# Optimization experiments

Hardware: AMD Instinct MI355X
Metric: run time of the kernel (lower is better)

## Reference

```python
import math
import jax, jax.numpy as jnp
from jax import lax

D_MODEL = 1024
BATCH = 16
SEQ = 256
DEPTH = 4
DEC_BATCH = 2
DEC_SEQ = 1024

GRID_W = 64
EPS = 1e-6
D_FF = 2816
N_MOD = 9
N_EVEN = (DEPTH + 1) // 2
N_ODD = DEPTH // 2
POOL_SIZES = (2, 4, 8, 16)
POOL_GROUPS = 4
POOL_CH = 64
A_W = POOL_GROUPS * POOL_CH
DN_HEADS = 6
DN_DK = 128
DN_DV = 128
DN_CONV = 3
DN_CHUNK = 64
QK_W = DN_HEADS * DN_DK
B_W = DN_HEADS * DN_DV
CONV_CH = 2 * QK_W + B_W
P_EVEN = A_W + CONV_CH + B_W + 4 * DN_HEADS
O_EVEN = A_W + B_W
SGU_CHUNK = 128
SGU_HEADS = 6
SGU_CH = 128
C_W = SGU_HEADS * SGU_CH
FN_GROUPS = 4
FN_CH = 64
F_W = FN_GROUPS * FN_CH
P_ODD = 2 * C_W + F_W
O_ODD = C_W + F_W


F32 = jnp.float32


def _rms_norm(x, w):
    xf = x.astype(F32)
    y = xf * lax.rsqrt(jnp.mean(xf * xf, axis=-1, keepdims=True) + EPS)
    return (y * w.astype(F32)).astype(x.dtype)


def _modulate(h, shift, scale):
    return h * (1 + scale) + shift


def _swiglu(h, w_gate, w_up, w_down):
    return (jax.nn.silu(h @ w_gate) * (h @ w_up)) @ w_down


def _l2norm(x):
    return x * lax.rsqrt(jnp.sum(x * x, axis=-1, keepdims=True) + EPS)


def _grid_pos_embed(n_tok, dtype):
    rows = n_tok // GRID_W
    r = jnp.broadcast_to(jnp.arange(rows, dtype=F32)[:, None], (rows, GRID_W)).reshape(-1)
    col = jnp.broadcast_to(jnp.arange(GRID_W, dtype=F32)[None, :], (rows, GRID_W)).reshape(-1)
    quarter = D_MODEL // 4
    freq = jnp.exp(-math.log(10000.0) * jnp.arange(quarter, dtype=F32) / quarter)

    def emb(p):
        ang = p[:, None] * freq[None, :]
        return jnp.concatenate([jnp.sin(ang), jnp.cos(ang)], axis=-1)

    return jnp.concatenate([emb(r), emb(col)], axis=-1).astype(dtype)


def _pool_mixer(p, w, scale):
    bn, n, _ = p.shape
    pf = p.astype(F32).reshape(bn, n, POOL_GROUPS, POOL_CH)
    csum = jnp.concatenate([jnp.zeros_like(pf[:, :1]), jnp.cumsum(pf, axis=1)], axis=1)
    t = jnp.arange(n)
    outs = []
    for gi, size in enumerate(POOL_SIZES):
        lo = jnp.clip(t - size // 2, 0, n)
        hi = jnp.clip(t + size // 2, 0, n)
        cnt = (hi - lo).astype(F32)[None, :, None]
        cg = csum[:, :, gi]
        outs.append((cg[:, hi] - cg[:, lo]) / cnt - pf[:, :, gi])
    d = jnp.stack(outs, axis=2)
    y = jnp.einsum('blgc,gce->blge', d, w.astype(F32)).reshape(bn, n, A_W)
    return (y * scale.astype(F32)).astype(p.dtype)


def _short_conv(x, w):
    n = x.shape[1]
    pad = DN_CONV // 2
    xp = jnp.pad(x, ((0, 0), (pad, pad), (0, 0)))
    y = xp[:, 0:n] * w[0]
    for tap in range(1, DN_CONV):
        y = y + xp[:, tap:tap + n] * w[tap]
    return y


def _gated_delta_chunked(q, k, v, g, beta, s0):
    bn, n, nh, dk = q.shape
    dv = v.shape[-1]
    nc = n // DN_CHUNK
    cs = DN_CHUNK

    def chunks(t):
        t = t.reshape((bn, nc, cs, nh) + t.shape[3:])
        return jnp.moveaxis(t, 3, 1)

    q, k, v, g, beta = (chunks(t) for t in (q, k, v, g, beta))
    q = q * (dk ** -0.5)
    gc = jnp.cumsum(g, axis=-1)
    idx = jnp.arange(cs)
    lower = idx[:, None] >= idx[None, :]
    strict = idx[:, None] > idx[None, :]
    decay = jnp.exp(jnp.where(lower, gc[..., :, None] - gc[..., None, :], -jnp.inf))
    kb = k * beta[..., None]
    m = jnp.where(strict, jnp.einsum('bhnik,bhnjk->bhnij', kb, k) * decay, 0.0)
    eye = jnp.eye(cs, dtype=F32)
    tinv = lax.linalg.triangular_solve(eye + m, jnp.broadcast_to(eye, m.shape),
                                       left_side=True, lower=True)
    u = tinv @ (v * beta[..., None])
    w = tinv @ (kb * jnp.exp(gc)[..., None])
    a_intra = jnp.einsum('bhnik,bhnjk->bhnij', q, k) * decay
    q_dec = q * jnp.exp(gc)[..., None]
    k_dec = k * jnp.exp(gc[..., -1:] - gc)[..., None]
    g_last = jnp.exp(gc[..., -1])

    def step(s, inp):
        q_i, k_i, u_i, w_i, a_i, gl_i = inp
        v_new = u_i - w_i @ s
        o = q_i @ s + a_i @ v_new
        s = s * gl_i[..., None, None] + jnp.einsum('bhck,bhcv->bhkv', k_i, v_new)
        return s, o

    xs = tuple(jnp.moveaxis(t, 2, 0) for t in (q_dec, k_dec, u, w, a_intra, g_last))
    s_final, o = lax.scan(step, s0, xs)
    o = jnp.moveaxis(jnp.moveaxis(o, 0, 2), 1, 3).reshape(bn, n, nh, dv)
    return o, s_final


def _deltanet_mixer(qkv, z, b_f, b_b, a_f, a_b, conv_w, a_log, dt_bias, norm_w, s0):
    bn, n, _ = qkv.shape
    hq = jax.nn.silu(_short_conv(qkv.astype(F32), conv_w.astype(F32)))
    q, k, v = jnp.split(hq, [QK_W, 2 * QK_W], axis=-1)
    q = _l2norm(q.reshape(bn, n, DN_HEADS, DN_DK))
    k = _l2norm(k.reshape(bn, n, DN_HEADS, DN_DK))
    v = v.reshape(bn, n, DN_HEADS, DN_DV)
    a_log = a_log.astype(F32)
    dt_bias = dt_bias.astype(F32)
    s0 = s0.astype(F32)
    g_f = -jnp.exp(a_log[0]) * jax.nn.softplus(a_f.astype(F32) + dt_bias[0])
    g_b = -jnp.exp(a_log[1]) * jax.nn.softplus(a_b.astype(F32) + dt_bias[1])
    beta_f = jax.nn.sigmoid(b_f.astype(F32))
    beta_b = jax.nn.sigmoid(b_b.astype(F32))
    o_f, s_f = _gated_delta_chunked(q, k, v, g_f, beta_f, s0[:, 0])
    rev = lambda t: jnp.flip(t, axis=1)
    o_b, s_b = _gated_delta_chunked(rev(q), rev(k), rev(v), rev(g_b), rev(beta_b), s0[:, 1])
    o = o_f + rev(o_b)
    o = o * lax.rsqrt(jnp.mean(o * o, axis=-1, keepdims=True) + EPS) * norm_w.astype(F32)
    o = o * jax.nn.silu(z.astype(F32).reshape(bn, n, DN_HEADS, DN_DV))
    return o.reshape(bn, n, B_W).astype(qkv.dtype), jnp.stack([s_f, s_b], axis=1)


def _sgu_mixer(uv, norm_w, w_s, b_s):
    bn, n, _ = uv.shape
    u, v = jnp.split(jax.nn.gelu(uv), 2, axis=-1)
    vf = v.astype(F32)
    mu = jnp.mean(vf, axis=-1, keepdims=True)
    var = jnp.mean(jnp.square(vf - mu), axis=-1, keepdims=True)
    vn = (vf - mu) * lax.rsqrt(var + EPS) * norm_w.astype(F32)
    vn = vn.reshape(bn, n // SGU_CHUNK, SGU_CHUNK, SGU_HEADS, SGU_CH)
    mixed = jnp.einsum('hps,bnshc->bnphc', w_s.astype(F32), vn) + b_s.astype(F32).T[:, :, None]
    return u * mixed.reshape(bn, n, C_W).astype(u.dtype)


def _fourier_mixer(f, w):
    bn, n, _ = f.shape
    ff = f.astype(F32).reshape(bn, n, FN_GROUPS, FN_CH)
    spec = jnp.fft.fft2(ff, axes=(1, 3), norm='ortho').real
    y = jnp.einsum('blgc,gce->blge', spec, w.astype(F32)).reshape(bn, n, F_W)
    return y.astype(f.dtype)


def _trunk(x, cond, init_state, ffn1_norm, ffn1_w_gate, ffn1_w_up, ffn1_w_down, mix_norm,
           ffn2_norm, ffn2_w_gate, ffn2_w_up, ffn2_w_down, ada_w, ada_b, ev_w_in, ev_w_out,
           pool_w, pool_scale, dn_conv_w, dn_a_log, dn_dt_bias, dn_norm_w, od_w_in, od_w_out,
           sgu_norm, sgu_w, sgu_b, fnet_w, final_norm):
    ev_splits = [A_W, A_W + CONV_CH, A_W + CONV_CH + B_W, A_W + CONV_CH + B_W + DN_HEADS,
                 A_W + CONV_CH + B_W + 2 * DN_HEADS, A_W + CONV_CH + B_W + 3 * DN_HEADS]
    final_states = []
    for l in range(DEPTH):
        mod = (jax.nn.silu(cond) @ ada_w[l] + ada_b[l])[:, None, :]
        sh1, sc1, g1, sh2, sc2, g2, sh3, sc3, g3 = jnp.split(mod, N_MOD, axis=-1)
        h = _modulate(_rms_norm(x, ffn1_norm[l]), sh1, sc1)
        x = x + 0.5 * g1 * _swiglu(h, ffn1_w_gate[l], ffn1_w_up[l], ffn1_w_down[l])
        h = _modulate(_rms_norm(x, mix_norm[l]), sh2, sc2)
        if l % 2 == 0:
            e = l // 2
            p_a, qkv, z, b_f, b_b, a_f, a_b = jnp.split(h @ ev_w_in[e], ev_splits, axis=-1)
            y_a = _pool_mixer(p_a, pool_w[e], pool_scale[e])
            y_b, s_fin = _deltanet_mixer(qkv, z, b_f, b_b, a_f, a_b, dn_conv_w[e], dn_a_log[e],
                                         dn_dt_bias[e], dn_norm_w[e], init_state[:, e])
            final_states.append(s_fin)
            mix = jnp.concatenate([y_a, y_b], axis=-1) @ ev_w_out[e]
        else:
            j = l // 2
            uv, f = jnp.split(h @ od_w_in[j], [2 * C_W], axis=-1)
            y_c = _sgu_mixer(uv, sgu_norm[j], sgu_w[j], sgu_b[j])
            y_d = _fourier_mixer(f, fnet_w[j])
            mix = jnp.concatenate([y_c, y_d], axis=-1) @ od_w_out[j]
        x = x + g2 * mix
        h = _modulate(_rms_norm(x, ffn2_norm[l]), sh3, sc3)
        x = x + 0.5 * g3 * _swiglu(h, ffn2_w_gate[l], ffn2_w_up[l], ffn2_w_down[l])
    return _rms_norm(x, final_norm), jnp.stack(final_states, axis=1)


def setup_inputs(seed: int = 0) -> dict:
    key = jax.random.key(seed)
    ks = iter(jax.random.split(key, 40))

    def nrm(shape, scale):
        return jax.random.normal(next(ks), shape, F32) * scale

    def gain(shape):
        return 1.0 + 0.02 * jax.random.normal(next(ks), shape, F32)

    d = D_MODEL
    a_log = jnp.log(jax.random.uniform(next(ks), (N_EVEN, 2, DN_HEADS), F32, 1.0, 16.0))
    dt = jnp.exp(jax.random.uniform(next(ks), (N_EVEN, 2, DN_HEADS), F32)
                 * (math.log(0.1) - math.log(0.001)) + math.log(0.001))
    dt_bias = dt + jnp.log(-jnp.expm1(-dt))
    return {
        'x_prompt': nrm((BATCH, SEQ, d), 1.0),
        'x_sample': nrm((DEC_BATCH, DEC_SEQ, d), 1.0),
        'state_delta': nrm((DEC_BATCH, N_EVEN, 2, DN_HEADS, DN_DK, DN_DV), DN_DK ** -0.5),
        'c': nrm((DEC_BATCH, d), 1.0),
        'c_ctx': nrm((d,), 1.0),
        'ffn1_norm': gain((DEPTH, d)),
        'ffn1_w_gate': nrm((DEPTH, d, D_FF), d ** -0.5),
        'ffn1_w_up': nrm((DEPTH, d, D_FF), d ** -0.5),
        'ffn1_w_down': nrm((DEPTH, D_FF, d), D_FF ** -0.5),
        'mix_norm': gain((DEPTH, d)),
        'ffn2_norm': gain((DEPTH, d)),
        'ffn2_w_gate': nrm((DEPTH, d, D_FF), d ** -0.5),
        'ffn2_w_up': nrm((DEPTH, d, D_FF), d ** -0.5),
        'ffn2_w_down': nrm((DEPTH, D_FF, d), D_FF ** -0.5),
        'ada_w': nrm((DEPTH, d, N_MOD * d), 0.5 * d ** -0.5),
        'ada_b': nrm((DEPTH, N_MOD * d), 0.02),
        'ev_w_in': nrm((N_EVEN, d, P_EVEN), d ** -0.5),
        'ev_w_out': nrm((N_EVEN, O_EVEN, d), O_EVEN ** -0.5),
        'pool_w': nrm((N_EVEN, POOL_GROUPS, POOL_CH, POOL_CH), POOL_CH ** -0.5),
        'pool_scale': gain((N_EVEN, A_W)),
        'dn_conv_w': nrm((N_EVEN, DN_CONV, CONV_CH), DN_CONV ** -0.5),
        'dn_a_log': a_log,
        'dn_dt_bias': dt_bias,
        'dn_norm_w': gain((N_EVEN, DN_DV)),
        'od_w_in': nrm((N_ODD, d, P_ODD), d ** -0.5),
        'od_w_out': nrm((N_ODD, O_ODD, d), O_ODD ** -0.5),
# ... rest of the reference not shown
```

## Files before the change

### kernel.hip

```cpp
#include <hip/hip_runtime.h>
#include <cstdio>
#include <cstdint>

#ifndef ONE_LAUNCH
#define ONE_LAUNCH 1
#endif

#define GAS __attribute__((address_space(1)))
#define LAS __attribute__((address_space(3)))
#define CAS __attribute__((address_space(4)))
typedef unsigned short bf16;
typedef float f32x4 __attribute__((ext_vector_type(4)));
typedef float f32x2 __attribute__((ext_vector_type(2)));
typedef short bf16x8 __attribute__((ext_vector_type(8)));
typedef unsigned u32x4 __attribute__((ext_vector_type(4)));
typedef unsigned u32x2 __attribute__((ext_vector_type(2)));

constexpr int D = 1024, NCTX = 4096, NLAT = 2048, M = 6144, FF = 2816, DEPTH = 4;
constexpr int CTX_B = 16, CTX_L = 256, LAT_B = 2, LAT_L = 1024;
constexpr int NUP = 2 * FF;
constexpr int P_EVEN = 3352, P_EVEN_PAD = 3584, P_ODD = 1792;
constexpr int LDP = 3584;
constexpr int NH = 6, DK = 128;
constexpr float EPS = 1e-6f;
// ... 106 lines not shown
        }
    }
    __syncthreads();
}

struct Args { const float* in[31]; float* out; unsigned char* ws; int ph_lo, ph_hi; };
enum { I_XP = 0, I_XS, I_STATE, I_C, I_CCTX, I_F1N, I_F1G, I_F1U, I_F1D, I_MIXN, I_F2N, I_F2G, I_F2U, I_F2D, I_ADAW, I_ADAB, I_EVIN, I_EVOUT,
       I_POOLW, I_POOLS, I_CONVW, I_ALOG, I_DTB, I_DNNW, I_ODIN, I_ODOUT, I_SGUN, I_SGUW, I_SGUB, I_FNETW, I_FINN };

struct Frame {
    LAS unsigned char* lds;
    int tid, lane, wave, vcu, G;
    const CAS Args* a;
};

#define DS_READ128(dst, addr) asm volatile("ds_read_b128 %0, %1" : "=v"(dst) : "v"((unsigned)(addr)))
__device__ __forceinline__ void lgkm_wait(int n) {
    switch (n) { case 0: asm volatile("s_waitcnt lgkmcnt(0)" ::: "memory"); break; case 1: asm volatile("s_waitcnt lgkmcnt(1)" ::: "memory"); break;
                 case 2: asm volatile("s_waitcnt lgkmcnt(2)" ::: "memory"); break; default: asm volatile("s_waitcnt lgkmcnt(3)" ::: "memory"); break; }
}
__device__ __forceinline__ void vm_wait(int n) {
    switch (n) { case 0: asm volatile("s_waitcnt vmcnt(0)" ::: "memory"); break; case 4: asm volatile("s_waitcnt vmcnt(4)" ::: "memory"); break;
                 case 5: asm volatile("s_waitcnt vmcnt(5)" ::: "memory"); break; case 6: asm volatile("s_waitcnt vmcnt(6)" ::: "memory"); break;
                 case 7: asm volatile("s_waitcnt vmcnt(7)" ::: "memory"); break; case 8: asm volatile("s_waitcnt vmcnt(8)" ::: "memory"); break;
                 case 9: asm volatile("s_waitcnt vmcnt(9)" ::: "memory"); break; default: asm volatile("s_waitcnt vmcnt(0)" ::: "memory"); break; }
}
template <int NFRAG, class Epi>
__device__ __forceinline__ void gemm_tile(LAS unsigned char* lds, const int tid, const bf16* A, const bf16* Bt, int K, int row0, int col0, const Epi& E) {
    constexpr int BN = 32 * NFRAG, NPB = BN / 8, A_BYTES = 192 * 128, B_BYTES = BN * 128, STAGE = A_BYTES + B_BYTES, NBI = (NPB + 7) / 8;
    constexpr int NS = (3 * STAGE <= LDS_MAIN) ? 3 : 2;
    static_assert(NS * STAGE <= LDS_MAIN, "LDS");
    const int lane = tid & 63, wid = __builtin_amdgcn_readfirstlane(tid >> 6), wm = wid >> 1, wn = wid & 1, fr = lane & 15, fq = lane >> 4;
    const int r = lane >> 3, slot = lane & 7;
    const int srow = wid * 8 + r;
    const int chunk = slot ^ ((srow >> 1) & 7);
    const char* gA = (const char*)(A + (size_t)(row0 + srow) * K) + chunk * 16;
    const char* gB = (const char*)(Bt + (size_t)(col0 + srow) * K) + chunk * 16;
    const size_t pstep = (size_t)64 * K * 2;
    const int nt = K / 64;
    const int nbw = (NPB - wid + 7) / 8;
    const unsigned ldsb = (unsigned)(uintptr_t)lds;
    const int rowA0 = wm * 48 + fr, rowB0 = wn * NFRAG * 16 + fr;
    int offA[2], offB[2];
#pragma unroll
    for (int kk = 0; kk < 2; ++kk) {
        offA[kk] = rowA0 * 128 + (((kk * 4 + fq) ^ ((rowA0 >> 1) & 7)) << 4);
        offB[kk] = A_BYTES + rowB0 * 128 + (((kk * 4 + fq) ^ ((rowB0 >> 1) & 7)) << 4);
    }
    f32x4 acc[3][NFRAG];
#pragma unroll
    for (int i = 0; i < 3; ++i)
#pragma unroll
        for (int j = 0; j < NFRAG; ++j) acc[i][j] = (f32x4){0.f, 0.f, 0.f, 0.f};

#define GEMM_STAGE(buf, t) do { LAS unsigned char* sA_ = lds + (buf) * STAGE + wid * 1024; \
        _Pragma("unroll") for (int i_ = 0; i_ < 3; ++i_) \
            __builtin_amdgcn_global_load_lds((const unsigned*)(gA + i_ * pstep + (size_t)(t) * 128), (LAS unsigned*)(sA_ + i_ * 8192), 16, 0, 0); \
        _Pragma("unroll") for (int i_ = 0; i_ < NBI; ++i_) if (wid + 8 * i_ < NPB) \
            __builtin_amdgcn_global_load_lds((const unsigned*)(gB + i_ * pstep + (size_t)(t) * 128), (LAS unsigned*)(sA_ + A_BYTES + i_ * 8192), 16, 0, 0); } while (0)

    GEMM_STAGE(0, 0);
    if (NS == 3) GEMM_STAGE(1, 1);
    int sbuf = 0;
    for (int t = 0; t < nt; ++t) {
        if (NS == 3) {
            if (t + 1 < nt) { if (nbw == NBI) vm_wait(3 + NBI); else vm_wait(3 + NBI - 1); } else vm_wait(0);
            __builtin_amdgcn_s_barrier();
            if (t + 2 < nt) { const int nb_ = (sbuf >= 1) ? sbuf - 1 : 2; GEMM_STAGE(nb_, t + 2); }
        } else {
            asm volatile("s_waitcnt vmcnt(0)" ::: "memory");
            __syncthreads();
            if (t + 1 < nt) GEMM_STAGE((t + 1) & 1, t + 1);
        }
        {
            const unsigned sbo = (unsigned)sbuf * STAGE;
            const unsigned aA0 = ldsb + sbo + offA[0], aA1 = ldsb + sbo + offA[1], aB0 = ldsb + sbo + offB[0], aB1 = ldsb + sbo + offB[1];
            bf16x8 af[2][3], bq[4];
#pragma unroll
            for (int mf = 0; mf < 3; ++mf) { DS_READ128(af[0][mf], aA0 + mf * 2048); }
#pragma unroll
            for (int mf = 0; mf < 3; ++mf) { DS_READ128(af[1][mf], aA1 + mf * 2048); }
            constexpr int TOT = 2 * NFRAG;
#pragma unroll
            for (int f = 0; f < 3; ++f) { DS_READ128(bq[f], aB0 + f * 2048); }
#pragma unroll
            for (int f = 0; f < TOT; ++f) {
                if (f + 3 < TOT) { const int g = f + 3; DS_READ128(bq[g & 3], ((g >= NFRAG) ? aB1 + (g - NFRAG) * 2048 : aB0 + g * 2048)); }
                const int outstanding = (f + 3 < TOT) ? 3 : (TOT - 1 - f);
                lgkm_wait(outstanding);
                asm volatile("" : "+v"(bq[f & 3]));
                __builtin_amdgcn_sched_barrier(0);
                const int kk = (f >= NFRAG) ? 1 : 0, nf = f - kk * NFRAG;
#pragma unroll
                for (int mf = 0; mf < 3; ++mf) acc[mf][nf] = __builtin_amdgcn_mfma_f32_16x16x32_bf16(bq[f & 3], af[kk][mf], acc[mf][nf], 0, 0, 0);
            }
        }
        sbuf = (sbuf + 1 == NS) ? 0 : sbuf + 1;
    }
#undef GEMM_STAGE
    __syncthreads();
    E.stage((LAS float*)lds, tid, row0, col0, BN);
    __syncthreads();
    E.template operator()<NFRAG>(acc, row0 + wm * 48 + fr, col0 + wn * NFRAG * 16 + fq * 4, fq, (const LAS float*)lds, wm * 48 + fr, wn * NFRAG * 16 + fq * 4);
    asm volatile("s_waitcnt vmcnt(0)" ::: "memory");
    __syncthreads();
}

struct Pre { const float* ss; const float* bias; };
__device__ __forceinline__ void pre_stage(const Pre& p, LAS float* sc, int tid, int row0, int col0, int BN) {
    if (tid < 192) sc[tid] = rsq_f(p.ss[row0 + tid] * (1.f / D) + EPS);
    for (int i = tid; i < 3 * BN; i += 512) { const int c = i / BN, j = i - c * BN; sc[256 + i] = p.bias[c * NBMAX + col0 + j]; }
}
struct EpiUp {
    bf16* H; Pre pre;
    __device__ __forceinline__ void stage(LAS float* sc, int tid, int row0, int col0, int BN) const { pre_stage(pre, sc, tid, row0, col0, BN); }
    template <int NFRAG> __device__ __forceinline__ void operator()(f32x4 (&acc)[3][NFRAG], int row, int colq, int, const LAS float* sc, int lrow, int lcol) const {
#pragma unroll
        for (int mf = 0; mf < 3; ++mf) {
            const int rr = row + mf * 16; const float rs = sc[lrow + mf * 16];
            const LAS float* bp = sc + 256 + cond_of_row(rr) * (32 * NFRAG) + lcol;
#pragma unroll
            for (int nf = 0; nf < NFRAG; ++nf) {
                const f32x4 v = acc[mf][nf] * rs + *(const LAS f32x4*)(bp + nf * 16);
                *(unsigned*)(H + (size_t)rr * FF + ((colq + nf * 16) >> 1)) = pk2(silu_f(v[0]) * v[2], silu_f(v[1]) * v[3]);
            }
        }
    }
};
struct EpiRes {
    float* X; const float* mod; int layer, gidx; float scale;
    bf16* XS; float* ssn; const float* nwn; int ln, wn;
    __device__ __forceinline__ void stage(LAS float* sc, int tid, int, int col0, int BN) const {
        for (int i = tid; i < 3 * BN; i += 512) {
            const int c = i / BN, j = i - c * BN;
            sc[256 + i] = mod[((size_t)(layer * 3 + c) * 9 + gidx) * 1024 + col0 + j] * scale;
            sc[256 + 3 * BN + i] = nwn[col0 + j] * (mod[((size_t)(ln * 3 + c) * 9 + wn * 3 + 1) * 1024 + col0 + j] + 1.0f);
        }
    }
    template <int NFRAG> __device__ __forceinline__ void operator()(f32x4 (&acc)[3][NFRAG], int row, int colq, int fq, const LAS float* sc, int, int lcol) const {
        constexpr int BN = 32 * NFRAG;
        f32x4 xv[3][NFRAG];
#pragma unroll
        for (int mf = 0; mf < 3; ++mf)
#pragma unroll
            for (int nf = 0; nf < NFRAG; ++nf) xv[mf][nf] = *(const f32x4*)(X + (size_t)(row + mf * 16) * D + colq + nf * 16);
#pragma unroll
        for (int mf = 0; mf < 3; ++mf) {
            const int rr = row + mf * 16, cnd = cond_of_row(rr);
            const LAS float* gp = sc + 256 + cnd * BN + lcol; const LAS float* cp = sc + 256 + 3 * BN + cnd * BN + lcol;
            float ssq = 0.f;
#pragma unroll
            for (int nf = 0; nf < NFRAG; ++nf) {
                const int c = colq + nf * 16;
                const f32x4 x = xv[mf][nf] + acc[mf][nf] * *(const LAS f32x4*)(gp + nf * 16);
                *(f32x4*)(X + (size_t)rr * D + c) = x;
                if (ssn) {
                    const f32x4 hs = x * *(const LAS f32x4*)(cp + nf * 16);
                    u32x2 w; w.x = pk2(hs[0], hs[1]); w.y = pk2(hs[2], hs[3]);
                    *(u32x2*)(XS + (size_t)rr * D + c) = w;
                    ssq += (x[0] * x[0] + x[1] * x[1]) + (x[2] * x[2] + x[3] * x[3]);
                }
            }
            if (ssn) { ssq += __shfl_xor(ssq, 16); ssq += __shfl_xor(ssq, 32); if (fq == 0) atomicAdd(ssn + rr, ssq); }
        }
    }
};
struct EpiStore {
    bf16* P; float* GT; Pre pre;
    __device__ __forceinline__ void stage(LAS float* sc, int tid, int row0, int col0, int BN) const { pre_stage(pre, sc, tid, row0, col0, BN); }
    template <int NFRAG> __device__ __forceinline__ void operator()(f32x4 (&acc)[3][NFRAG], int row, int colq, int, const LAS float* sc, int lrow, int lcol) const {
#pragma unroll
        for (int mf = 0; mf < 3; ++mf) {
            const int rr = row + mf * 16; const float rs = sc[lrow + mf * 16];
            const LAS float* bp = sc + 256 + cond_of_row(rr) * (32 * NFRAG) + lcol;
#pragma unroll
            for (int nf = 0; nf < NFRAG; ++nf) {
                const f32x4 v = acc[mf][nf] * rs + *(const LAS f32x4*)(bp + nf * 16);
                const int c = colq + nf * 16;
                u32x2 w; w.x = pk2(v[0], v[1]); w.y = pk2(v[2], v[3]);
                *(u32x2*)(P + (size_t)rr * LDP + c) = w;
                if (c >= 3328 && c < 3352) *(f32x4*)(GT + (size_t)rr * 24 + (c - 3328)) = v;
            }
        }
    }
};

template <int NFRAG, class Epi>
__device__ __forceinline__ void gemm_phase(Frame& F, const bf16* A, const bf16* Bt, int K, int N, const Epi& E) {
    constexpr int BN = 32 * NFRAG;
    const int NT = N / BN, nitems = 32 * NT;
    for (int i = F.vcu; i < nitems; i += F.G) {
        const int panel = (i >> 3) & 31, ct = (i & 7) + 8 * (i >> 8);
        gemm_tile<NFRAG, Epi>(F.lds, F.tid, A, Bt, K, panel * 192, ct * BN, E);
    }
}

__device__ __forceinline__ void transpose_item(const float* W, int K, int N, int ldw, bf16* WT, int mode, LAS float* scr, int item, int lane, const float* shp, float* biasp) {
    const int nblk = (N + 63) / 64, kb = item / nblk, nb = item % nblk, k0 = 64 * kb, n0 = 64 * nb;
    const int lc = (lane & 15) * 4, lr = lane >> 4;
    f32x4 v[16];
#pragma unroll
    for (int i = 0; i < 16; ++i) v[i] = (n0 + lc < N) ? *(const f32x4*)(W + (size_t)(k0 + 4 * i + lr) * ldw + n0 + lc) : (f32x4){0.f, 0.f, 0.f, 0.f};
    float sh0 = 0.f, sh1 = 0.f, sh2 = 0.f;
    if (biasp) { sh0 = shp[k0 + lane]; sh1 = shp[9216 + k0 + lane]; sh2 = shp[2 * 9216 + k0 + lane]; }
#pragma unroll
    for (int i = 0; i < 16; ++i) { LAS float* p = scr + (4 * i + lr) * 65 + lc; p[0] = v[i][0]; p[1] = v[i][1]; p[2] = v[i][2]; p[3] = v[i][3]; }
    asm volatile("s_waitcnt lgkmcnt(0)" ::: "memory");
    const int c = lane & 7;
#pragma unroll
    for (int j = 0; j < 8; ++j) {
        const int nl = (lane >> 3) + 8 * j, n = n0 + nl; const LAS float* s = scr + (8 * c) * 65 + nl;
        u32x4 o; o.x = pk2(s[0 * 65], s[1 * 65]); o.y = pk2(s[2 * 65], s[3 * 65]); o.z = pk2(s[4 * 65], s[5 * 65]); o.w = pk2(s[6 * 65], s[7 * 65]);
        const int dr = (mode == 0) ? n : ((n >> 1) * 4 + (n & 1) + (mode == 2 ? 2 : 0));
        if (n < N) *(u32x4*)(WT + (size_t)dr * K + k0 + 8 * c) = o;
    }
    if (biasp) {
        float b0 = 0.f, b1 = 0.f, b2 = 0.f;
#pragma unroll
        for (int kk = 0; kk < 64; ++kk) {
            const float w = scr[kk * 65 + lane];
            b0 += w * __builtin_bit_cast(float, __builtin_amdgcn_readlane(__builtin_bit_cast(int, sh0), kk));
            b1 += w * __builtin_bit_cast(float, __builtin_amdgcn_readlane(__builtin_bit_cast(int, sh1), kk));
            b2 += w * __builtin_bit_cast(float, __builtin_amdgcn_readlane(__builtin_bit_cast(int, sh2), kk));
        }
        const int n = n0 + lane, dr = (mode == 0) ? n : ((n >> 1) * 4 + (n & 1) + (mode == 2 ? 2 : 0));
        if (n < N) { atomicAdd(biasp + dr, b0); atomicAdd(biasp + NBMAX + dr, b1); atomicAdd(biasp + 2 * NBMAX + dr, b2); }
    }
    asm volatile("s_waitcnt lgkmcnt(0)" ::: "memory");
}

__device__ __forceinline__ void phase_setup(Frame& F) {
    const CAS Args& a = *F.a;
    unsigned char* ws = a.ws;
    {
        LAS float* sc = (LAS float*)F.lds;
        LAS float* red = sc + 3 * 1024;
        for (int i = F.tid; i < 3 * 1024; i += 512) { const int c = i >> 10, k = i & 1023; const float v = (c == 0) ? a.in[I_CCTX][k] : a.in[I_C][(c - 1) * 1024 + k]; sc[i] = silu_f(v); }
        __syncthreads();
        float* mod = (float*)(ws + WS_MOD);
        for (int it = F.vcu; it < 4 * 72; it += F.G) {
            const int l = it / 72, cb = it % 72, q = F.tid & 31, kg = F.tid >> 5;
            const float* W = a.in[I_ADAW] + (size_t)l * 1024 * 9216 + cb * 128 + q * 4;
            f32x4 s0 = {0, 0, 0, 0}, s1 = s0, s2 = s0;
#pragma unroll 4
            for (int k = kg * 64; k < kg * 64 + 64; ++k) {
                const f32x4 w = *(const f32x4*)(W + (size_t)k * 9216);
                s0 += w * sc[k]; s1 += w * sc[1024 + k]; s2 += w * sc[2048 + k];
            }
            LAS float* rp = red + (kg * 32 + q) * 12;
#pragma unroll
            for (int j = 0; j < 4; ++j) { rp[j] = s0[j]; rp[4 + j] = s1[j]; rp[8 + j] = s2[j]; }
            __syncthreads();
            if (F.tid < 384) {
                const int qq = F.tid / 12, v = F.tid % 12; float s = 0.f;
#pragma unroll
                for (int g = 0; g < 16; ++g) s += red[(g * 32 + qq) * 12 + v];
                const int c = v >> 2, j = v & 3, n = cb * 128 + qq * 4 + j;
                mod[(size_t)(l * 3 + c) * 9216 + n] = s + a.in[I_ADAB][l * 9216 + n];
            }
            __syncthreads();
        }
        __syncthreads();
    }
    {
        const int gw = F.vcu * 8 + F.wave, NGW = F.G * 8;
        for (int it = gw; it < 2 * NH * 16384 / 512; it += NGW) {
            const float* sp = a.in[I_SGUW] + (size_t)it * 512 + F.lane * 8;
            const f32x4 x0 = *(const f32x4*)sp, x1 = *(const f32x4*)(sp + 4);
            u32x4 o; o.x = pk2(x0[0], x0[1]); o.y = pk2(x0[2], x0[3]); o.z = pk2(x1[0], x1[1]); o.w = pk2(x1[2], x1[3]);
            *(u32x4*)((bf16*)(ws + WS_SGUW) + (size_t)it * 512 + F.lane * 8) = o;
        }
        __syncthreads();
    }
    {
        const int gw = F.vcu * 8 + F.wave, NGW = F.G * 8;
        for (int it = gw; it < 2 * (P_EVEN_PAD - P_EVEN); it += NGW) {
            const int e = it / (P_EVEN_PAD - P_EVEN), rr = P_EVEN + it % (P_EVEN_PAD - P_EVEN);
            u32x4* p = (u32x4*)((bf16*)(ws + WS_EVIN + (size_t)e * EVIN_SZ) + (size_t)rr * D);
            p[F.lane] = (u32x4){0, 0, 0, 0}; p[64 + F.lane] = (u32x4){0, 0, 0, 0};
        }
        float* X = (float*)(ws + WS_X);
        for (int row = gw; row < M; row += NGW) {
            float* xo = X + (size_t)row * D;
            if (row < NCTX) {
                const f32x4* src = (const f32x4*)(a.in[I_XP] + (size_t)row * D);
#pragma unroll
                for (int j = 0; j < 4; ++j) ((f32x4*)xo)[j * 64 + F.lane] = src[j * 64 + F.lane];
            } else {
                const int t = (row - NCTX) & (LAT_L - 1); const float pr = (float)(t >> 6), pc = (float)(t & 63);
                const float* src = a.in[I_XS] + (size_t)(row - NCTX) * D;
#pragma unroll
                for (int j = 0; j < 16; ++j) {
                    const int ch = j * 64 + F.lane, seg = ch >> 8, i = ch & 255;
                    const float freq = expf(-9.210340371976184f * (float)i * (1.0f / 256.0f));
                    const float ang = ((seg < 2) ? pr : pc) * freq;
                    const float pe = (seg & 1) ? cosf(ang) : sinf(ang);
                    xo[ch] = src[ch] + pe;
                }
            }
        }
    }
}

__device__ __forceinline__ const bf16* sub_weight(unsigned char* ws, int s, int& N) {
    const int l = s / 3, which = s % 3, e = l >> 1;
    if (which != 1) { N = NUP; return (const bf16*)(ws + WS_WUP + (size_t)(l * 2 + (which == 2 ? 1 : 0)) * WUP_SZ); }
    if ((l & 1) == 0) { N = P_EVEN_PAD; return (const bf16*)(ws + WS_EVIN + (size_t)e * EVIN_SZ); }
    N = 2048; return (const bf16*)(ws + WS_ODIN + (size_t)e * ODIN_SZ);
}
__device__ __forceinline__ void phase_init(Frame& F) {
    const CAS Args& a = *F.a; unsigned char* ws = a.ws;
// ... 516 lines not shown
    LAS float* xs = (LAS float*)F.lds;
    LAS float* dl = xs + 80 * 64;
    LAS float* wl = dl + 64 * 65;
    for (int it = F.vcu; it < (M / 64) * 4; it += F.G) {
        const int blk = it >> 2, g = it & 3, r0 = blk * 64; int s0, Ls; seq_of_row(r0, s0, Ls);
        __syncthreads();
        for (int i = F.tid; i < 80 * 16; i += 512) {
            const int rr = i >> 4, c4 = (i & 15) * 4, row = r0 - 8 + rr;
            const bool in = (row >= s0) && (row < s0 + Ls);
            const u32x2 pr = in ? *(const u32x2*)(P + (size_t)row * LDP + g * 64 + c4) : (u32x2){0, 0};
            *(LAS f32x4*)(xs + rr * 64 + c4) = (f32x4){__builtin_bit_cast(float, pr.x << 16), __builtin_bit_cast(float, pr.x & 0xffff0000u), __builtin_bit_cast(float, pr.y << 16), __builtin_bit_cast(float, pr.y & 0xffff0000u)};
        }
        for (int i = F.tid; i < 1024; i += 512) *(LAS f32x4*)(wl + i * 4) = *(const f32x4*)(pw + g * 4096 + i * 4);
        __syncthreads();
        {
            const int t = F.tid >> 3, c8 = (F.tid & 7) * 8, row = r0 + t, tl = row - s0, half = 1 << g;
            const int lo = max(tl - half, 0), hi = min(tl + half, Ls);
            float sum[8];
#pragma unroll
            for (int q = 0; q < 8; ++q) sum[q] = 0.f;
            for (int p = lo; p < hi; ++p) {
                const LAS float* xr = xs + (p - tl + t + 8) * 64 + c8;
                const f32x4 a0 = *(const LAS f32x4*)xr, a1 = *(const LAS f32x4*)(xr + 4);
#pragma unroll
                for (int q = 0; q < 4; ++q) { sum[q] += a0[q]; sum[4 + q] += a1[q]; }
            }
            const float inv = 1.0f / (float)(hi - lo);
            const LAS float* xc = xs + (t + 8) * 64 + c8;
#pragma unroll
            for (int q = 0; q < 8; ++q) dl[t * 65 + c8 + q] = sum[q] * inv - xc[q];
        }
        __syncthreads();
        {
            const int t = F.tid >> 3, e8 = (F.tid & 7) * 8;
            float y[8];
#pragma unroll
            for (int q = 0; q < 8; ++q) y[q] = 0.f;
            for (int c = 0; c < 64; ++c) {
                const float d = dl[t * 65 + c];
                const f32x4 w0 = *(const LAS f32x4*)(wl + c * 64 + e8), w1 = *(const LAS f32x4*)(wl + c * 64 + e8 + 4);
#pragma unroll
                for (int q = 0; q < 4; ++q) { y[q] += d * w0[q]; y[4 + q] += d * w1[q]; }
            }
            const f32x4 s0v = *(const f32x4*)(ps + g * 64 + e8), s1v = *(const f32x4*)(ps + g * 64 + e8 + 4);
            u32x4 o; o.x = pk2(y[0] * s0v[0], y[1] * s0v[1]); o.y = pk2(y[2] * s0v[2], y[3] * s0v[3]); o.z = pk2(y[4] * s1v[0], y[5] * s1v[1]); o.w = pk2(y[6] * s1v[2], y[7] * s1v[3]);
            *(u32x4*)(Y + (size_t)(r0 + t) * D + g * 64 + e8) = o;
        }
    }
    __syncthreads();
}

struct EpiOdd {
    bf16* G; float* ZR; float* ZI; float* ST; Pre pre;
    __device__ __forceinline__ void stage(LAS float* sc, int tid, int row0, int col0, int BN) const { pre_stage(pre, sc, tid, row0, col0, BN); }
    template <int NFRAG> __device__ __forceinline__ void operator()(f32x4 (&acc)[3][NFRAG], int row, int colq, int fq, const LAS float* sc, int lrow, int lcol) const {
        const int ct = colq >> 8;
        if (ct < 6) {
#pragma unroll
            for (int mf = 0; mf < 3; ++mf) {
                const int rr = row + mf * 16; float s1 = 0.f, s2 = 0.f;
                const float rs = sc[lrow + mf * 16]; const LAS float* bp = sc + 256 + cond_of_row(rr) * (32 * NFRAG) + lcol;
#pragma unroll
                for (int nf = 0; nf < NFRAG; ++nf) {
                    const f32x4 v = acc[mf][nf] * rs + *(const LAS f32x4*)(bp + nf * 16);
                    const float g0 = gelu_tanh(v[0]), g1 = gelu_tanh(v[1]), g2 = gelu_tanh(v[2]), g3 = gelu_tanh(v[3]);
                    u32x2 w; w.x = pk2(g0, g1); w.y = pk2(g2, g3);
                    *(u32x2*)(G + (size_t)rr * 1536 + colq + nf * 16) = w;
                    s1 += (g0 + g1) + (g2 + g3); s2 += (g0 * g0 + g1 * g1) + (g2 * g2 + g3 * g3);
                }
                if (ct >= 3) {
                    s1 += __shfl_xor(s1, 16); s1 += __shfl_xor(s1, 32); s2 += __shfl_xor(s2, 16); s2 += __shfl_xor(s2, 32);
                    if (fq == 0) { atomicAdd(ST + (size_t)rr * 2, s1); atomicAdd(ST + (size_t)rr * 2 + 1, s2); }
                }
            }
        } else {
            float* Z = (ct == 6) ? ZR : ZI; const int cb = colq - ct * 256;
#pragma unroll
            for (int mf = 0; mf < 3; ++mf) {
                const int rr = row + mf * 16; const float rs = sc[lrow + mf * 16]; const LAS float* bp = sc + 256 + cond_of_row(rr) * (32 * NFRAG) + lcol;
#pragma unroll
                for (int nf = 0; nf < NFRAG; ++nf) *(f32x4*)(Z + (size_t)rr * 256 + cb + nf * 16) = acc[mf][nf] * rs + *(const LAS f32x4*)(bp + nf * 16);
            }
        }
    }
};

constexpr double c_pi = 3.14159265358979323846;
constexpr double c_sin_poly(double x) { double t = x, s = x; for (int i = 1; i < 14; ++i) { t *= -x * x / ((2 * i) * (2 * i + 1)); s += t; } return s; }
constexpr double c_cos_poly(double x) { double t = 1, s = 1; for (int i = 1; i < 14; ++i) { t *= -x * x / ((2 * i - 1) * (2 * i)); s += t; } return s; }
constexpr int c_bitrev(int x, int n) { int r = 0; for (int b = 1; b < n; b <<= 1) { r = (r << 1) | (x & 1); x >>= 1; } return r; }
template <int N, int HALF, int BASE, int J>
__device__ __forceinline__ void fft_bf(float (&re)[N], float (&im)[N]) {
    constexpr int ia = BASE + J, ib = ia + HALF;
    constexpr float c = (float)c_cos_poly(c_pi * J / HALF), s = (float)c_sin_poly(c_pi * J / HALF);
    const float ar = re[ia], ai = im[ia], br = re[ib], bi = im[ib];
    re[ia] = ar + br; im[ia] = ai + bi;
    const float dr = ar - br, di = ai - bi;
    if constexpr (J == 0) { re[ib] = dr; im[ib] = di; }
    else if constexpr (2 * J == HALF) { re[ib] = di; im[ib] = -dr; }
    else { re[ib] = dr * c + di * s; im[ib] = di * c - dr * s; }
    if constexpr (J + 1 < HALF) fft_bf<N, HALF, BASE, J + 1>(re, im);
    else if constexpr (BASE + 2 * HALF < N) fft_bf<N, HALF, BASE + 2 * HALF, 0>(re, im);
    else if constexpr (HALF > 1) fft_bf<N, HALF / 2, 0, 0>(re, im);
}
template <int R, int P>
__device__ __forceinline__ void fa_store(const float (&zr)[R], const float (&zi)[R], float* BR, float* BI, int row0, int n2, int col, const LAS float* twN) {
    constexpr int k1 = c_bitrev(P, R);
    const int t = k1 * n2; const float c = twN[t], s = twN[R * R + t];
    const size_t o = (size_t)(row0 + k1 * R + n2) * 256 + col;
    BR[o] = c * zr[P] + s * zi[P]; BI[o] = c * zi[P] - s * zr[P];
    if constexpr (P + 1 < R) fa_store<R, P + 1>(zr, zi, BR, BI, row0, n2, col, twN);
}
template <int R>
__device__ __forceinline__ void fourier_a_item(const float* ZR, const float* ZI, float* BR, float* BI, int row0, int n2, const LAS float* twN, int col) {
    float zr[R], zi[R];
#pragma unroll
    for (int n1 = 0; n1 < R; ++n1) { const size_t o = (size_t)(row0 + R * n1 + n2) * 256 + col; zr[n1] = ZR[o]; zi[n1] = ZI[o]; }
    fft_bf<R, R / 2, 0, 0>(zr, zi);
    fa_store<R, 0>(zr, zi, BR, BI, row0, n2, col, twN);
}
template <int R, int P>
__device__ __forceinline__ void fc_store(const float (&br)[R], bf16* Y, int row0, int k1, int col) {
    constexpr int k2 = c_bitrev(P, R);
    Y[(size_t)(row0 + k1 + R * k2) * D + 768 + col] = (bf16)f2bf(br[P] * (1.0f / R));
    if constexpr (P + 1 < R) fc_store<R, P + 1>(br, Y, row0, k1, col);
}
template <int R>
// ... 111 lines not shown
        case 1: { EpiRes E{X, mod, l, 2, 0.5f, XS, ssb + (size_t)(3 * l + 1) * M, a.in[I_MIXN] + l * D, l, 1}; gemm_phase<4, EpiRes>(F, HH, (const bf16*)(ws + WS_WDN + (size_t)(l * 2) * WDN_SZ), FF, D, E); } break;
        case 2: { if ((l & 1) == 0) { EpiStore E{(bf16*)(ws + WS_P), (float*)(ws + WS_AG), PRE_OF(3 * l + 1)}; gemm_phase<7, EpiStore>(F, XS, (const bf16*)(ws + WS_EVIN + (size_t)e * EVIN_SZ), D, P_EVEN_PAD, E); }
                  else { EpiOdd EO{(bf16*)(ws + WS_P), (float*)(ws + WS_ZR), (float*)(ws + WS_ZI), (float*)(ws + WS_CTL + CTL_ST_OFF) + (size_t)e * M * 2, PRE_OF(3 * l + 1)};
                         gemm_phase<8, EpiOdd>(F, XS, (const bf16*)(ws + WS_ODIN + (size_t)e * ODIN_SZ), D, 2048, EO); } } break;
        case 3: if ((l & 1) == 0) phase_dn_prep(F, e); else phase_odd_mix(F, e); break;
        case 4: if ((l & 1) == 0) phase_dn_scan(F, e); else phase_odd_fc(F); break;
        case 5: if ((l & 1) == 0) phase_dn_fin(F, e); break;
        case 6: { EpiRes E{X, mod, l, 5, 1.0f, XS, ssb + (size_t)(3 * l + 2) * M, a.in[I_F2N] + l * D, l, 2}; gemm_phase<4, EpiRes>(F, Y, (const bf16*)(ws + ((l & 1) ? WS_ODOUT : WS_EVOUT) + (size_t)e * SQ_SZ), D, D, E); } break;
        case 7: { EpiUp E{HH, PRE_OF(3 * l + 2)}; gemm_phase<11, EpiUp>(F, XS, (const bf16*)(ws + WS_WUP + (size_t)(l * 2 + 1) * WUP_SZ), D, NUP, E); } break;
        case 8: { const bool last = (l == DEPTH - 1);
                  EpiRes E{X, mod, l, 8, 0.5f, XS, last ? nullptr : ssb + (size_t)(3 * l + 3) * M, a.in[I_F1N] + (last ? l : l + 1) * D, last ? l : l + 1, 0};
                  gemm_phase<4, EpiRes>(F, HH, (const bf16*)(ws + WS_WDN + (size_t)(l * 2 + 1) * WDN_SZ), FF, D, E); } break;
    }
#undef PRE_OF
}

__global__ void __launch_bounds__(512, 2) mk_fwd(Args args) {
    extern __shared__ __attribute__((aligned(16))) unsigned char lds_raw[];
    Frame F;
    F.lds = (LAS unsigned char*)lds_raw;
    F.tid = threadIdx.x; F.lane = F.tid & 63; F.wave = __builtin_amdgcn_readfirstlane(F.tid >> 6);
    F.G = gridDim.x; { const int bx = blockIdx.x; F.vcu = (F.G % 8 == 0) ? (bx % 8) * (F.G / 8) + bx / 8 : bx; }
    const CAS Args* ap = (const CAS Args*)__builtin_amdgcn_kernarg_segment_ptr();
    F.a = ap;
    const int ph_lo = ap->ph_lo, ph_hi = ap->ph_hi;
    unsigned char* ws0 = ap->ws;
    volatile LAS unsigned* MISC = (volatile LAS unsigned*)(F.lds + LDS_MISC);
    if (F.tid < 64) MISC[F.tid] = 0u;
    __syncthreads();
    const bool multi = (ph_hi - ph_lo) > 1;
    XcdBarrier bar; bar.bar = (unsigned*)(ws0 + WS_CTL) + CW_BAR; bar.x = 0; bar.st = MISC + 8;
    if (multi) bar = xcd_barrier_post((unsigned*)(ws0 + WS_CTL) + CW_BAR, MISC + 8);
    for (int ph = ph_lo; ph < ph_hi; ++ph) {
        { const CAS Args* a2 = ap; asm volatile("" : "+s"(a2)); F.a = a2; }
        { int t_ = threadIdx.x; asm volatile("" : "+v"(t_)); F.tid = t_; F.lane = t_ & 63; F.wave = __builtin_amdgcn_readfirstlane(t_ >> 6); }
        if (!phase_active(ph)) continue;
        run_phase(F, ph);
        if (ph + 1 < ph_hi) xcd_barrier(bar);
    }
}

extern "C" void kernel_launch(void* const* d_in, const int* in_sizes, int n_in, void* d_out, int out_size, void* d_ws, size_t ws_size, hipStream_t stream) {
    static int grid = 0;
    if (grid == 0) {
        if (n_in != 31 || ws_size < WS_END) { fprintf(stderr, "kernel_launch: unexpected n_in %d or ws_size %zu (need %zu)\n", n_in, ws_size, (size_t)WS_END); grid = -1; return; }
        int dev = 0, cus = 0;
        if (hipGetDevice(&dev) != hipSuccess || hipDeviceGetAttribute(&cus, hipDeviceAttributeMultiprocessorCount, dev) != hipSuccess) { grid = -1; return; }
        if (hipFuncSetAttribute((const void*)mk_fwd, hipFuncAttributeMaxDynamicSharedMemorySize, LDS_BYTES) != hipSuccess) { fprintf(stderr, "kernel_launch: hipFuncSetAttribute failed\n"); grid = -1; return; }
        (void)hipGetLastError();
        grid = cus;
    }
    if (grid < 0) return;
    (void)hipMemsetAsync((char*)d_ws + WS_CTL, 0, CTL_BYTES, stream);
    (void)hipMemsetAsync((char*)d_ws + WS_BIAS, 0, (size_t)12 * 3 * NBMAX * 4, stream);
    Args a{};
    for (int i = 0; i < 31; ++i) a.in[i] = (const float*)d_in[i];
    a.out = (float*)d_out; a.ws = (unsigned char*)d_ws;
#if ONE_LAUNCH
    a.ph_lo = 0; a.ph_hi = N_PHASES;
    hipLaunchKernelGGL(mk_fwd, dim3(grid), dim3(512), LDS_BYTES, stream, a);
#else
    for (int ph = 0; ph < N_PHASES; ++ph) {
        a.ph_lo = ph; a.ph_hi = ph + 1;
        hipLaunchKernelGGL(mk_fwd, dim3(grid), dim3(512), LDS_BYTES, stream, a);
    }
#endif
}
```

Baseline: 2.121 ms.

## Prefetch epilogue operands, stage GEMM outputs through LDS, split-K adaLN projection

GEMM epilogues now prefetch their per-row scales, biases and the residual tile into registers before the K loop, so those global loads overlap the main loop instead of stalling after it. Epilogue outputs are written into an LDS image per wave and then stored to global as coalesced 16-byte rows, replacing scattered narrow stores. The adaLN modulation projection is restructured into split-K tiles with register-batched weight loads and atomic accumulation into a zeroed buffer, which adds parallelism and needs an extra memset. The trade-off is higher register pressure from the held residual tile, extra LDS traffic, and nondeterministic float atomics.

```diff
diff --git a/kernel.hip b/kernel.hip
--- a/kernel.hip
+++ b/kernel.hip
@@ -182,6 +182,8 @@
     for (int i = 0; i < 3; ++i)
 #pragma unroll
         for (int j = 0; j < NFRAG; ++j) acc[i][j] = (f32x4){0.f, 0.f, 0.f, 0.f};
+    typename Epi::template Hold<NFRAG> hold;
+    E.template preload<NFRAG>(hold, row0 + wm * 48 + fr, col0 + wn * NFRAG * 16 + fq * 4, tid, row0, col0);
 
 #define GEMM_STAGE(buf, t) do { LAS unsigned char* sA_ = lds + (buf) * STAGE + wid * 1024; \
         _Pragma("unroll") for (int i_ = 0; i_ < 3; ++i_) \
@@ -229,22 +231,43 @@
     }
 #undef GEMM_STAGE
     __syncthreads();
-    E.stage((LAS float*)lds, tid, row0, col0, BN);
+    E.template stage<NFRAG>(hold, (LAS float*)lds, tid);
     __syncthreads();
-    E.template operator()<NFRAG>(acc, row0 + wm * 48 + fr, col0 + wn * NFRAG * 16 + fq * 4, fq, (const LAS float*)lds, wm * 48 + fr, wn * NFRAG * 16 + fq * 4);
+    E.template operator()<NFRAG>(acc, hold, row0 + wm * 48 + fr, col0 + wn * NFRAG * 16 + fq * 4, fq, (const LAS float*)lds, wm * 48 + fr, wn * NFRAG * 16 + fq * 4);
     asm volatile("s_waitcnt vmcnt(0)" ::: "memory");
     __syncthreads();
 }
 
+template <int RB, int PITCH>
+__device__ __forceinline__ void image_store(const LAS unsigned char* img, unsigned char* dst, size_t ldb, int lane) {
+    constexpr int CPR = RB / 16, TOT = 48 * CPR;
+#pragma unroll
+    for (int j = 0; j < (TOT + 63) / 64; ++j) {
+        const int ci = lane + 64 * j;
+        if (ci < TOT) { const int r = ci / CPR, ch = ci - r * CPR; *(u32x4*)(dst + (size_t)r * ldb + ch * 16) = *(const LAS u32x4*)(img + r * PITCH + ch * 16); }
+    }
+}
 struct Pre { const float* ss; const float* bias; };
-__device__ __forceinline__ void pre_stage(const Pre& p, LAS float* sc, int tid, int row0, int col0, int BN) {
-    if (tid < 192) sc[tid] = rsq_f(p.ss[row0 + tid] * (1.f / D) + EPS);
-    for (int i = tid; i < 3 * BN; i += 512) { const int c = i / BN, j = i - c * BN; sc[256 + i] = p.bias[c * NBMAX + col0 + j]; }
+struct PreHold { float rs, b[3]; };
+__device__ __forceinline__ void pre_fetch(const Pre& p, PreHold& h, int tid, int row0, int col0, int BN) {
+    h.rs = (tid < 192) ? p.ss[row0 + tid] : 0.f;
+#pragma unroll
+    for (int q = 0; q < 3; ++q) { const int i = tid + 512 * q; const int c = i / BN, j = i - c * BN; h.b[q] = (i < 3 * BN) ? p.bias[c * NBMAX + col0 + j] : 0.f; }
+}
+__device__ __forceinline__ void pre_write(const PreHold& h, LAS float* sc, int tid, int BN) {
+    if (tid < 192) sc[tid] = rsq_f(h.rs * (1.f / D) + EPS);
+#pragma unroll
+    for (int q = 0; q < 3; ++q) { const int i = tid + 512 * q; if (i < 3 * BN) sc[256 + i] = h.b[q]; }
 }
 struct EpiUp {
     bf16* H; Pre pre;
-    __device__ __forceinline__ void stage(LAS float* sc, int tid, int row0, int col0, int BN) const { pre_stage(pre, sc, tid, row0, col0, BN); }
-    template <int NFRAG> __device__ __forceinline__ void operator()(f32x4 (&acc)[3][NFRAG], int row, int colq, int, const LAS float* sc, int lrow, int lcol) const {
+    template <int NFRAG> struct Hold { PreHold ph; };
+    template <int NFRAG> __device__ __forceinline__ void preload(Hold<NFRAG>& h, int, int, int tid, int row0, int col0) const { pre_fetch(pre, h.ph, tid, row0, col0, 32 * NFRAG); }
+    template <int NFRAG> __device__ __forceinline__ void stage(const Hold<NFRAG>& h, LAS float* sc, int tid) const { pre_write(h.ph, sc, tid, 32 * NFRAG); }
+    template <int NFRAG> __device__ __forceinline__ void operator()(f32x4 (&acc)[3][NFRAG], const Hold<NFRAG>&, int row, int colq, int fq, const LAS float* sc, int lrow, int lcol) const {
+        constexpr int RB = 16 * NFRAG;
+        const int wm = lrow / 48, wn = lcol / (16 * NFRAG), fr = lrow - wm * 48;
+        LAS unsigned char* img = (LAS unsigned char*)sc + 8192 + (wm * 2 + wn) * (48 * RB);
 #pragma unroll
         for (int mf = 0; mf < 3; ++mf) {
             const int rr = row + mf * 16; const float rs = sc[lrow + mf * 16];
@@ -252,28 +275,43 @@
 #pragma unroll
             for (int nf = 0; nf < NFRAG; ++nf) {
                 const f32x4 v = acc[mf][nf] * rs + *(const LAS f32x4*)(bp + nf * 16);
-                *(unsigned*)(H + (size_t)rr * FF + ((colq + nf * 16) >> 1)) = pk2(silu_f(v[0]) * v[2], silu_f(v[1]) * v[3]);
-            }
+                *(LAS unsigned*)(img + (mf * 16 + fr) * RB + nf * 16 + fq * 4) = pk2(silu_f(v[0]) * v[2], silu_f(v[1]) * v[3]);
+            }
+        }
+        const int lane = fq * 16 + fr;
+        bf16* hb = H + (size_t)(row - fr) * FF + ((colq - fq * 4) >> 1);
+#pragma unroll
+        for (int j = 0; j < (48 * NFRAG + 63) / 64; ++j) {
+            const int ci = lane + 64 * j;
+            if (ci < 48 * NFRAG) { const int r = ci / NFRAG, ch = ci - r * NFRAG; *(u32x4*)(hb + (size_t)r * FF + ch * 8) = *(const LAS u32x4*)(img + r * RB + ch * 16); }
         }
     }
 };
 struct EpiRes {
     float* X; const float* mod; int layer, gidx; float scale;
     bf16* XS; float* ssn; const float* nwn; int ln, wn;
-    __device__ __forceinline__ void stage(LAS float* sc, int tid, int, int col0, int BN) const {
-        for (int i = tid; i < 3 * BN; i += 512) {
-            const int c = i / BN, j = i - c * BN;
-            sc[256 + i] = mod[((size_t)(layer * 3 + c) * 9 + gidx) * 1024 + col0 + j] * scale;
-            sc[256 + 3 * BN + i] = nwn[col0 + j] * (mod[((size_t)(ln * 3 + c) * 9 + wn * 3 + 1) * 1024 + col0 + j] + 1.0f);
-        }
-    }
-    template <int NFRAG> __device__ __forceinline__ void operator()(f32x4 (&acc)[3][NFRAG], int row, int colq, int fq, const LAS float* sc, int, int lcol) const {
+    template <int NFRAG> struct Hold { f32x4 xv[3][NFRAG]; float g, c; };
+    template <int NFRAG> __device__ __forceinline__ void preload(Hold<NFRAG>& h, int row, int colq, int tid, int, int col0) const {
+        constexpr int BN = 32 * NFRAG; static_assert(3 * BN <= 512, "one vector element per thread");
+#pragma unroll
+        for (int mf = 0; mf < 3; ++mf)
+#pragma unroll
+            for (int nf = 0; nf < NFRAG; ++nf) h.xv[mf][nf] = *(const f32x4*)(X + (size_t)(row + mf * 16) * D + colq + nf * 16);
+        const int c = tid / BN, j = tid - c * BN; h.g = 0.f; h.c = 0.f;
+        if (tid < 3 * BN) {
+            h.g = mod[((size_t)(layer * 3 + c) * 9 + gidx) * 1024 + col0 + j] * scale;
+            h.c = nwn[col0 + j] * (mod[((size_t)(ln * 3 + c) * 9 + wn * 3 + 1) * 1024 + col0 + j] + 1.0f);
+        }
+    }
+    template <int NFRAG> __device__ __forceinline__ void stage(const Hold<NFRAG>& h, LAS float* sc, int tid) const {
         constexpr int BN = 32 * NFRAG;
-        f32x4 xv[3][NFRAG];
-#pragma unroll
-        for (int mf = 0; mf < 3; ++mf)
-#pragma unroll
-            for (int nf = 0; nf < NFRAG; ++nf) xv[mf][nf] = *(const f32x4*)(X + (size_t)(row + mf * 16) * D + colq + nf * 16);
+        if (tid < 3 * BN) { sc[256 + tid] = h.g; sc[256 + 3 * BN + tid] = h.c; }
+    }
+    template <int NFRAG> __device__ __forceinline__ void operator()(f32x4 (&acc)[3][NFRAG], const Hold<NFRAG>& h, int row, int colq, int fq, const LAS float* sc, int lrow, int lcol) const {
+        constexpr int BN = 32 * NFRAG, RBX = 64 * NFRAG, RBS = 32 * NFRAG, PX = RBX + 16, PS = RBS + 16;
+        const int wm = lrow / 48, wn = lcol / (16 * NFRAG), fr = lrow - wm * 48, lane = fq * 16 + fr;
+        LAS unsigned char* imx = (LAS unsigned char*)sc + 8192 + (wm * 2 + wn) * (48 * PX);
+        u32x2 hsw[3][NFRAG];
 #pragma unroll
         for (int mf = 0; mf < 3; ++mf) {
             const int rr = row + mf * 16, cnd = cond_of_row(rr);
@@ -281,24 +319,36 @@
             float ssq = 0.f;
 #pragma unroll
             for (int nf = 0; nf < NFRAG; ++nf) {
-                const int c = colq + nf * 16;
-                const f32x4 x = xv[mf][nf] + acc[mf][nf] * *(const LAS f32x4*)(gp + nf * 16);
-                *(f32x4*)(X + (size_t)rr * D + c) = x;
+                const f32x4 x = h.xv[mf][nf] + acc[mf][nf] * *(const LAS f32x4*)(gp + nf * 16);
+                *(LAS f32x4*)(imx + (mf * 16 + fr) * PX + nf * 64 + fq * 16) = x;
                 if (ssn) {
                     const f32x4 hs = x * *(const LAS f32x4*)(cp + nf * 16);
-                    u32x2 w; w.x = pk2(hs[0], hs[1]); w.y = pk2(hs[2], hs[3]);
-                    *(u32x2*)(XS + (size_t)rr * D + c) = w;
+                    hsw[mf][nf].x = pk2(hs[0], hs[1]); hsw[mf][nf].y = pk2(hs[2], hs[3]);
                     ssq += (x[0] * x[0] + x[1] * x[1]) + (x[2] * x[2] + x[3] * x[3]);
                 }
             }
             if (ssn) { ssq += __shfl_xor(ssq, 16); ssq += __shfl_xor(ssq, 32); if (fq == 0) atomicAdd(ssn + rr, ssq); }
+        }
+        const size_t o0 = (size_t)(row - fr) * D + (colq - fq * 4);
+        image_store<RBX, PX>(imx, (unsigned char*)(X + o0), (size_t)D * 4, lane);
+        if (ssn) {
+#pragma unroll
+            for (int mf = 0; mf < 3; ++mf)
+#pragma unroll
+                for (int nf = 0; nf < NFRAG; ++nf) *(LAS u32x2*)(imx + (mf * 16 + fr) * PS + nf * 32 + fq * 8) = hsw[mf][nf];
+            image_store<RBS, PS>(imx, (unsigned char*)(XS + o0), (size_t)D * 2, lane);
         }
     }
 };
 struct EpiStore {
     bf16* P; float* GT; Pre pre;
-    __device__ __forceinline__ void stage(LAS float* sc, int tid, int row0, int col0, int BN) const { pre_stage(pre, sc, tid, row0, col0, BN); }
-    template <int NFRAG> __device__ __forceinline__ void operator()(f32x4 (&acc)[3][NFRAG], int row, int colq, int, const LAS float* sc, int lrow, int lcol) const {
+    template <int NFRAG> struct Hold { PreHold ph; };
+    template <int NFRAG> __device__ __forceinline__ void preload(Hold<NFRAG>& h, int, int, int tid, int row0, int col0) const { pre_fetch(pre, h.ph, tid, row0, col0, 32 * NFRAG); }
+    template <int NFRAG> __device__ __forceinline__ void stage(const Hold<NFRAG>& h, LAS float* sc, int tid) const { pre_write(h.ph, sc, tid, 32 * NFRAG); }
+    template <int NFRAG> __device__ __forceinline__ void operator()(f32x4 (&acc)[3][NFRAG], const Hold<NFRAG>&, int row, int colq, int fq, const LAS float* sc, int lrow, int lcol) const {
+        constexpr int RB = 32 * NFRAG, PB = RB + 16;
+        const int wm = lrow / 48, wn = lcol / (16 * NFRAG), fr = lrow - wm * 48, lane = fq * 16 + fr;
+        LAS unsigned char* img = (LAS unsigned char*)sc + 8192 + (wm * 2 + wn) * (48 * PB);
 #pragma unroll
         for (int mf = 0; mf < 3; ++mf) {
             const int rr = row + mf * 16; const float rs = sc[lrow + mf * 16];
@@ -308,10 +358,11 @@
                 const f32x4 v = acc[mf][nf] * rs + *(const LAS f32x4*)(bp + nf * 16);
                 const int c = colq + nf * 16;
                 u32x2 w; w.x = pk2(v[0], v[1]); w.y = pk2(v[2], v[3]);
-                *(u32x2*)(P + (size_t)rr * LDP + c) = w;
+                *(LAS u32x2*)(img + (mf * 16 + fr) * PB + nf * 32 + fq * 8) = w;
                 if (c >= 3328 && c < 3352) *(f32x4*)(GT + (size_t)rr * 24 + (c - 3328)) = v;
             }
         }
+        image_store<RB, PB>(img, (unsigned char*)(P + (size_t)(row - fr) * LDP + (colq - fq * 4)), (size_t)LDP * 2, lane);
     }
 };
 
@@ -368,25 +419,30 @@
         for (int i = F.tid; i < 3 * 1024; i += 512) { const int c = i >> 10, k = i & 1023; const float v = (c == 0) ? a.in[I_CCTX][k] : a.in[I_C][(c - 1) * 1024 + k]; sc[i] = silu_f(v); }
         __syncthreads();
         float* mod = (float*)(ws + WS_MOD);
-        for (int it = F.vcu; it < 4 * 72; it += F.G) {
-            const int l = it / 72, cb = it % 72, q = F.tid & 31, kg = F.tid >> 5;
-            const float* W = a.in[I_ADAW] + (size_t)l * 1024 * 9216 + cb * 128 + q * 4;
+        for (int it = F.vcu; it < 4 * 288; it += F.G) {
+            const int l = it / 288, r_ = it % 288, kr = r_ / 36, seg = r_ % 36;
+            const int k0 = kr * 128 + F.wave * 16;
+            const float* W = a.in[I_ADAW] + (size_t)l * 1024 * 9216 + (size_t)k0 * 9216 + seg * 256 + F.lane * 4;
+            f32x4 w[16];
+#pragma unroll
+            for (int k = 0; k < 16; ++k) w[k] = *(const f32x4*)(W + (size_t)k * 9216);
             f32x4 s0 = {0, 0, 0, 0}, s1 = s0, s2 = s0;
-#pragma unroll 4
-            for (int k = kg * 64; k < kg * 64 + 64; ++k) {
-                const f32x4 w = *(const f32x4*)(W + (size_t)k * 9216);
-                s0 += w * sc[k]; s1 += w * sc[1024 + k]; s2 += w * sc[2048 + k];
-            }
-            LAS float* rp = red + (kg * 32 + q) * 12;
+#pragma unroll
+            for (int k = 0; k < 16; ++k) { s0 += w[k] * sc[k0 + k]; s1 += w[k] * sc[1024 + k0 + k]; s2 += w[k] * sc[2048 + k0 + k]; }
+            LAS float* rp = red + (F.wave * 64 + F.lane) * 12;
 #pragma unroll
             for (int j = 0; j < 4; ++j) { rp[j] = s0[j]; rp[4 + j] = s1[j]; rp[8 + j] = s2[j]; }
             __syncthreads();
-            if (F.tid < 384) {
-                const int qq = F.tid / 12, v = F.tid % 12; float s = 0.f;
-#pragma unroll
-                for (int g = 0; g < 16; ++g) s += red[(g * 32 + qq) * 12 + v];
-                const int c = v >> 2, j = v & 3, n = cb * 128 + qq * 4 + j;
-                mod[(size_t)(l * 3 + c) * 9216 + n] = s + a.in[I_ADAB][l * 9216 + n];
+            if (F.tid < 256) {
+                const int ln = F.tid >> 2, j = F.tid & 3, n = seg * 256 + F.tid;
+#pragma unroll
+                for (int c = 0; c < 3; ++c) {
+                    float s = 0.f;
+#pragma unroll
+                    for (int wv = 0; wv < 8; ++wv) s += red[(wv * 64 + ln) * 12 + c * 4 + j];
+                    if (kr == 0) s += a.in[I_ADAB][l * 9216 + n];
+                    atomicAdd(mod + (size_t)(l * 3 + c) * 9216 + n, s);
+                }
             }
             __syncthreads();
         }
@@ -1009,9 +1065,14 @@
 
 struct EpiOdd {
     bf16* G; float* ZR; float* ZI; float* ST; Pre pre;
-    __device__ __forceinline__ void stage(LAS float* sc, int tid, int row0, int col0, int BN) const { pre_stage(pre, sc, tid, row0, col0, BN); }
-    template <int NFRAG> __device__ __forceinline__ void operator()(f32x4 (&acc)[3][NFRAG], int row, int colq, int fq, const LAS float* sc, int lrow, int lcol) const {
+    template <int NFRAG> struct Hold { PreHold ph; };
+    template <int NFRAG> __device__ __forceinline__ void preload(Hold<NFRAG>& h, int, int, int tid, int row0, int col0) const { pre_fetch(pre, h.ph, tid, row0, col0, 32 * NFRAG); }
+    template <int NFRAG> __device__ __forceinline__ void stage(const Hold<NFRAG>& h, LAS float* sc, int tid) const { pre_write(h.ph, sc, tid, 32 * NFRAG); }
+    template <int NFRAG> __device__ __forceinline__ void operator()(f32x4 (&acc)[3][NFRAG], const Hold<NFRAG>&, int row, int colq, int fq, const LAS float* sc, int lrow, int lcol) const {
         const int ct = colq >> 8;
+        constexpr int RB = 32 * NFRAG, PB = RB + 16;
+        const int wm = lrow / 48, wn = lcol / (16 * NFRAG), fr = lrow - wm * 48, lane = fq * 16 + fr;
+        LAS unsigned char* img = (LAS unsigned char*)sc + 8192 + (wm * 2 + wn) * (48 * PB);
         if (ct < 6) {
 #pragma unroll
             for (int mf = 0; mf < 3; ++mf) {
@@ -1022,7 +1083,7 @@
                     const f32x4 v = acc[mf][nf] * rs + *(const LAS f32x4*)(bp + nf * 16);
                     const float g0 = gelu_tanh(v[0]), g1 = gelu_tanh(v[1]), g2 = gelu_tanh(v[2]), g3 = gelu_tanh(v[3]);
                     u32x2 w; w.x = pk2(g0, g1); w.y = pk2(g2, g3);
-                    *(u32x2*)(G + (size_t)rr * 1536 + colq + nf * 16) = w;
+                    *(LAS u32x2*)(img + (mf * 16 + fr) * PB + nf * 32 + fq * 8) = w;
                     s1 += (g0 + g1) + (g2 + g3); s2 += (g0 * g0 + g1 * g1) + (g2 * g2 + g3 * g3);
                 }
                 if (ct >= 3) {
@@ -1030,6 +1091,7 @@
                     if (fq == 0) { atomicAdd(ST + (size_t)rr * 2, s1); atomicAdd(ST + (size_t)rr * 2 + 1, s2); }
                 }
             }
+            image_store<RB, PB>(img, (unsigned char*)(G + (size_t)(row - fr) * 1536 + (colq - fq * 4)), (size_t)1536 * 2, lane);
         } else {
             float* Z = (ct == 6) ? ZR : ZI; const int cb = colq - ct * 256;
 #pragma unroll
@@ -1247,6 +1309,7 @@
     }
     if (grid < 0) return;
     (void)hipMemsetAsync((char*)d_ws + WS_CTL, 0, CTL_BYTES, stream);
+    (void)hipMemsetAsync((char*)d_ws + WS_MOD, 0, (size_t)4 * 3 * 9216 * 4, stream);
     (void)hipMemsetAsync((char*)d_ws + WS_BIAS, 0, (size_t)12 * 3 * NBMAX * 4, stream);
     Args a{};
     for (int i = 0; i < 31; ++i) a.in[i] = (const float*)d_in[i];
```

Result: faster. 1.970 ms (-7.2%).
